# Performance work log

Hardware: AMD Instinct MI355X
Metric: run time of the kernel (lower is better)

The kernel has to match this reference:

```python
import jax, jax.numpy as jnp
from jax import lax

D_MODEL = 1024
BATCH = 4
SEQ = 4096
DEPTH = 2

GRID_W = 64
CTX_LEN = 256
EPS = 1e-6
ROPE_BASE = 10000.0

CONV_CH = 256
CONV_K = 31
RET_HEADS = 4
RET_DK = 64
RET_DV = 64
RET_CHUNK = 64
MLA_HEADS = 8
MLA_Q_RANK = 256
MLA_KV_RANK = 128
MLA_NOPE = 64
MLA_ROPE = 32
MLA_V = 64
D_MIX = CONV_CH + RET_HEADS * RET_DV + MLA_HEADS * MLA_V
PROJ_SIZES = (2 * CONV_CH, RET_HEADS * RET_DK, RET_HEADS * RET_DK, RET_HEADS * RET_DV, RET_HEADS * RET_DV,
              MLA_Q_RANK, MLA_KV_RANK, MLA_ROPE)
D_IN = 2 * CONV_CH + 2 * RET_HEADS * RET_DK + 2 * RET_HEADS * RET_DV + MLA_Q_RANK + MLA_KV_RANK + MLA_ROPE
D_FF = ((8 * D_MODEL // 3 + 255) // 256) * 256
ATTN_BLOCK = 128


def rmsnorm(x, g):
    xf = x.astype(jnp.float32)
    y = xf * lax.rsqrt(jnp.mean(xf * xf, axis=-1, keepdims=True) + EPS)
    return (y * g.astype(jnp.float32)).astype(x.dtype)


def layernorm(x, g, b):
    xf = x.astype(jnp.float32)
    mu = jnp.mean(xf, axis=-1, keepdims=True)
    var = jnp.mean(jnp.square(xf - mu), axis=-1, keepdims=True)
    y = (xf - mu) * lax.rsqrt(var + EPS)
    return (y * g.astype(jnp.float32) + b.astype(jnp.float32)).astype(x.dtype)


def modulate(h, shift, scale):
    return h * (1.0 + scale[:, None, :]) + shift[:, None, :]


def _rotate_half_axis(x, pos):
    f = x.shape[-1] // 2
    inv = ROPE_BASE ** (-jnp.arange(f, dtype=jnp.float32) / f)
    ang = pos.astype(jnp.float32)[:, None] * inv[None, :]
    cos = jnp.cos(ang)[None, :, None, :]
    sin = jnp.sin(ang)[None, :, None, :]
    xf = x.astype(jnp.float32)
    x1, x2 = xf[..., :f], xf[..., f:]
    return jnp.concatenate([x1 * cos - x2 * sin, x1 * sin + x2 * cos], axis=-1).astype(x.dtype)


def rope_2d(x, row, col):
    h = x.shape[-1] // 2
    return jnp.concatenate([_rotate_half_axis(x[..., :h], row), _rotate_half_axis(x[..., h:], col)], axis=-1)


def split_proj(p):
    B, T, _ = p.shape
    parts = []
    off = 0
    for s in PROJ_SIZES:
        parts.append(p[..., off:off + s])
        off += s
    a, q, k, v, g, cq, ckv, kr = parts
    q = q.reshape(B, T, RET_HEADS, RET_DK)
    k = k.reshape(B, T, RET_HEADS, RET_DK) * (RET_DK ** -0.5)
    v = v.reshape(B, T, RET_HEADS, RET_DV)
    return a, q, k, v, g, cq, ckv, kr


def conv_module(a, w_dw, b_dw, ln_g, ln_b):
    u, gt = jnp.split(a, 2, axis=-1)
    y = u * jax.nn.sigmoid(gt)
    y = lax.conv_general_dilated(y, w_dw[:, None, :], window_strides=(1,),
                                 padding=[(CONV_K // 2, CONV_K // 2)],
                                 dimension_numbers=('NWC', 'WIO', 'NWC'),
                                 feature_group_count=CONV_CH) + b_dw
    return jax.nn.silu(layernorm(y, ln_g, ln_b))


def retention_dir(q, k, v, log_g, s0, strict):
    B, T, H, DK = q.shape
    DV = v.shape[-1]
    C = RET_CHUNK
    N = T // C

    def chunks(t):
        return t.astype(jnp.float32).reshape(B, N, C, H, t.shape[-1]).transpose(1, 0, 3, 2, 4)

    qc, kc, vc = chunks(q), chunks(k), chunks(v)
    lg = log_g.astype(jnp.float32)[:, None]
    idx = jnp.arange(C, dtype=jnp.float32)
    diff = idx[:, None] - idx[None, :]
    mask = (diff > 0) if strict else (diff >= 0)
    dmat = jnp.where(mask[None], jnp.exp(lg[:, :, None] * jnp.maximum(diff, 0.0)[None]), 0.0)
    xi = jnp.exp(lg * (idx + 1.0))[:, :, None]
    zeta = jnp.exp(lg * (C - 1.0 - idx))[:, :, None]
    g_chunk = jnp.exp(lg * C)[:, :, None]

    def step(s, inp):
        qi, ki, vi = inp
        inner = jnp.einsum('bhcd,bhmd->bhcm', qi, ki) * dmat
        o = jnp.einsum('bhcm,bhmv->bhcv', inner, vi) + jnp.einsum('bhcd,bhdv->bhcv', qi, s) * xi
        s = s * g_chunk + jnp.einsum('bhmd,bhmv->bhdv', ki * zeta, vi)
        return s, o

    s, o = lax.scan(step, s0, (qc, kc, vc))
    o = o.transpose(1, 0, 3, 2, 4).reshape(B, T, H, DV)
    return o, s


def retention_bidir(q, k, v, log_g, s_fwd, s_bwd):
    o_f, sf = retention_dir(q, k, v, log_g[0], s_fwd, False)
    o_b, sb = retention_dir(q[:, ::-1], k[:, ::-1], v[:, ::-1], log_g[1], s_bwd, True)
    return o_f + o_b[:, ::-1], sf, sb


def retention_final_states(k, v, log_g):
    T = k.shape[1]
    pos = jnp.arange(T, dtype=jnp.float32)
    lg = log_g.astype(jnp.float32)
    wf = jnp.exp(lg[0][None, :] * (T - 1.0 - pos)[:, None])
    wb = jnp.exp(lg[1][None, :] * pos[:, None])
    kf = k.astype(jnp.float32)
    vf = v.astype(jnp.float32)
    sf = jnp.einsum('bthd,th,bthv->bhdv', kf, wf, vf)
    sb = jnp.einsum('bthd,th,bthv->bhdv', kf, wb, vf)
    return sf, sb


def head_groupnorm(o, g):
    B, T, H, DV = o.shape
    mu = jnp.mean(o, axis=-1, keepdims=True)
    var = jnp.mean(jnp.square(o - mu), axis=-1, keepdims=True)
    y = ((o - mu) * lax.rsqrt(var + EPS)).reshape(B, T, H * DV)
    return y * g.astype(jnp.float32)


def mla_q(cq, q_norm_g, w_uq, row, col):
    B, T, _ = cq.shape
    q = (rmsnorm(cq, q_norm_g) @ w_uq).reshape(B, T, MLA_HEADS, MLA_NOPE + MLA_ROPE)
    q_nope, q_rope = q[..., :MLA_NOPE], q[..., MLA_NOPE:]
    if row is not None:
        q_rope = rope_2d(q_rope, row, col)
    return jnp.concatenate([q_nope, q_rope], axis=-1)


def mla_kv(ckv, kr, kv_norm_g, w_ukv, row, col):
    B, T, _ = ckv.shape
    kv = (rmsnorm(ckv, kv_norm_g) @ w_ukv).reshape(B, T, MLA_HEADS, MLA_NOPE + MLA_V)
    k_nope, v = kv[..., :MLA_NOPE], kv[..., MLA_NOPE:]
    kr = kr[:, :, None, :]
    if row is not None:
        kr = rope_2d(kr, row, col)
    k = jnp.concatenate([k_nope, jnp.broadcast_to(kr, (B, T, MLA_HEADS, MLA_ROPE))], axis=-1)
    return k, v


def block_attention(q, k, v):
    B, T, H, dq = q.shape
    dv = v.shape[-1]
    nb = T // ATTN_BLOCK
    scale = dq ** -0.5
    qb = q.reshape(B, nb, ATTN_BLOCK, H, dq).transpose(1, 0, 2, 3, 4)

    def one(qi):
        s = jnp.einsum('bqhd,bkhd->bhqk', qi, k).astype(jnp.float32) * scale
        p = jax.nn.softmax(s, axis=-1).astype(v.dtype)
        return jnp.einsum('bhqk,bkhd->bqhd', p, v)

    o = lax.map(one, qb)
    return o.transpose(1, 0, 2, 3, 4).reshape(B, T, H * dv)


def mixer_out(a, o_ret, g, att, conv_w, conv_b, conv_ln_g, conv_ln_b, ret_gn_g, w_out):
    y_conv = conv_module(a, conv_w, conv_b, conv_ln_g, conv_ln_b)
    y_ret = head_groupnorm(o_ret, ret_gn_g).astype(g.dtype) * jax.nn.silu(g)
    return jnp.concatenate([y_conv, y_ret, att], axis=-1) @ w_out


def swiglu(h, w1, w2):
    u, gt = jnp.split(h @ w1, 2, axis=-1)
    return (jax.nn.silu(gt) * u) @ w2


def setup_inputs(seed: int = 0) -> dict:
    key = jax.random.key(seed)
    ks = iter(jax.random.split(key, 32))
    L = DEPTH

    def nrm(shape, scale):
        return jax.random.normal(next(ks), shape, jnp.float32) * scale

    def gain(n):
        return 1.0 + nrm((L, n), 0.02)

    base = jnp.log1p(-jnp.power(2.0, -5.0 - jnp.arange(RET_HEADS, dtype=jnp.float32)))
    return {
        "x": nrm((BATCH, SEQ, D_MODEL), 1.0),
        "c": nrm((BATCH, D_MODEL), 1.0),
        "ctx": nrm((BATCH, CTX_LEN, D_MODEL), 1.0),
        "c_ctx": nrm((D_MODEL,), 1.0),
        "mod_w": nrm((L, D_MODEL, 6 * D_MODEL), 0.5 * D_MODEL ** -0.5),
        "mod_b": nrm((L, 6 * D_MODEL), 0.02),
        "pre1_g": gain(D_MODEL),
        "post1_g": gain(D_MODEL),
        "pre2_g": gain(D_MODEL),
        "post2_g": gain(D_MODEL),
        "w_in": nrm((L, D_MODEL, D_IN), D_MODEL ** -0.5),
        "conv_w": nrm((L, CONV_K, CONV_CH), CONV_K ** -0.5),
        "conv_b": nrm((L, CONV_CH), 0.02),
        "conv_ln_g": gain(CONV_CH),
        "conv_ln_b": nrm((L, CONV_CH), 0.02),
        "ret_log_decay": base[None, None, :] * jnp.exp(nrm((L, 2, RET_HEADS), 0.1)),
        "ret_gn_g": gain(RET_HEADS * RET_DV),
        "mla_q_norm_g": gain(MLA_Q_RANK),
        "mla_w_uq": nrm((L, MLA_Q_RANK, MLA_HEADS * (MLA_NOPE + MLA_ROPE)), MLA_Q_RANK ** -0.5),
        "mla_kv_norm_g": gain(MLA_KV_RANK),
        "mla_w_ukv": nrm((L, MLA_KV_RANK, MLA_HEADS * (MLA_NOPE + MLA_V)), MLA_KV_RANK ** -0.5),
        "w_out": nrm((L, D_MIX, D_MODEL), D_MIX ** -0.5),
        "ffn_w_in": nrm((L, D_MODEL, 2 * D_FF), D_MODEL ** -0.5),
        "ffn_w_out": nrm((L, D_FF, D_MODEL), D_FF ** -0.5),
    }


def reference(x, c, ctx, c_ctx, mod_w, mod_b, pre1_g, post1_g, pre2_g, post2_g, w_in, conv_w, conv_b,
              conv_ln_g, conv_ln_b, ret_log_decay, ret_gn_g, mla_q_norm_g, mla_w_uq, mla_kv_norm_g, mla_w_ukv,
              w_out, ffn_w_in, ffn_w_out):
    B, T, _ = x.shape
    ROWS = T // GRID_W
    row = jnp.repeat(jnp.arange(ROWS, dtype=jnp.int32), GRID_W)
    col = jnp.tile(jnp.arange(GRID_W, dtype=jnp.int32), ROWS)
    xc = ctx
    for l in range(DEPTH):
        last = l == DEPTH - 1
        sh1, sc1, g1, sh2, sc2, g2 = jnp.split(jax.nn.silu(c) @ mod_w[l] + mod_b[l], 6, axis=-1)
        csh1, csc1, cg1, csh2, csc2, cg2 = jnp.split(jax.nn.silu(c_ctx)[None] @ mod_w[l] + mod_b[l], 6, axis=-1)

        pl = modulate(rmsnorm(x, pre1_g[l]), sh1, sc1) @ w_in[l]
        pc = modulate(rmsnorm(xc, pre1_g[l]), csh1, csc1) @ w_in[l]
        aL, qL, kL, vL, gL, cqL, ckvL, krL = split_proj(pl)
        aC, qC, kC, vC, gC, cqC, ckvC, krC = split_proj(pc)

        lgd = ret_log_decay[l]
        if last:
            sf, sb = retention_final_states(kC, vC, lgd)
        else:
            zeros = jnp.zeros((B, RET_HEADS, RET_DK, RET_DV), jnp.float32)
            oC_ret, sf, sb = retention_bidir(qC, kC, vC, lgd, zeros, zeros)
        oL_ret, _, _ = retention_bidir(rope_2d(qL, row, col), rope_2d(kL, row, col), vL, lgd, sf, sb)

        kmC, vmC = mla_kv(ckvC, krC, mla_kv_norm_g[l], mla_w_ukv[l], None, None)
        kmL, vmL = mla_kv(ckvL, krL, mla_kv_norm_g[l], mla_w_ukv[l], row, col)
        qmL = mla_q(cqL, mla_q_norm_g[l], mla_w_uq[l], row, col)
        attL = block_attention(qmL, jnp.concatenate([kmC, kmL], axis=1), jnp.concatenate([vmC, vmL], axis=1))

        yL = mixer_out(aL, oL_ret, gL, attL, conv_w[l], conv_b[l], conv_ln_g[l], conv_ln_b[l], ret_gn_g[l], w_out[l])
        x = x + g1[:, None, :] * rmsnorm(yL, post1_g[l])
        if not last:
            qmC = mla_q(cqC, mla_q_norm_g[l], mla_w_uq[l], None, None)
            attC = block_attention(qmC, kmC, vmC)
            yC = mixer_out(aC, oC_ret, gC, attC, conv_w[l], conv_b[l], conv_ln_g[l], conv_ln_b[l], ret_gn_g[l], w_out[l])
            xc = xc + cg1[:, None, :] * rmsnorm(yC, post1_g[l])

        hL = swiglu(modulate(rmsnorm(x, pre2_g[l]), sh2, sc2), ffn_w_in[l], ffn_w_out[l])
        x = x + g2[:, None, :] * rmsnorm(hL, post2_g[l])
        if not last:
            hC = swiglu(modulate(rmsnorm(xc, pre2_g[l]), csh2, csc2), ffn_w_in[l], ffn_w_out[l])
            xc = xc + cg2[:, None, :] * rmsnorm(hC, post2_g[l])
    return x
```

## Files before the change

kernel.hip:

```cpp
#include <hip/hip_runtime.h>
#include <hip/hip_cooperative_groups.h>
#include <stdint.h>
#include <cstdio>
namespace cg = cooperative_groups;

typedef unsigned short bf16_t;
typedef __attribute__((ext_vector_type(8))) short bf16x8;
typedef __attribute__((ext_vector_type(16))) float f32x16;
typedef __attribute__((ext_vector_type(4))) unsigned u32x4;

#define DEV __device__ __forceinline__
#define MFMA(a, b, c) __builtin_amdgcn_mfma_f32_32x32x16_bf16((a), (b), (c), 0, 0, 0)

constexpr int DM = 1024;
constexpr int NB = 4;
constexpr int SEQ = 4096;
constexpr int CTXL = 256;
constexpr int NL = NB * SEQ;
constexpr int NC = NB * CTXL;
constexpr int MR = NL + NC;
constexpr int DIN = 1952;
constexpr int PST = 2048;
constexpr int DFF = 2816;
constexpr int SKV = CTXL + SEQ;
constexpr float EPSF = 1e-6f;

constexpr size_t WT_WIN = 0;
constexpr size_t WT_WOUT = WT_WIN + (size_t)2048 * 1024 * 2;
constexpr size_t WT_FIN = WT_WOUT + (size_t)1024 * 1024 * 2;
constexpr size_t WT_FOUT = WT_FIN + (size_t)5632 * 1024 * 2;
constexpr size_t WT_UQ = WT_FOUT + (size_t)1024 * 2816 * 2;
constexpr size_t WT_UKV = WT_UQ + (size_t)1024 * 256 * 2;
constexpr size_t OFF_MODV = WT_UKV + (size_t)1024 * 128 * 2;
constexpr size_t OFF_TAB16 = OFF_MODV + (size_t)2 * 5 * 6144 * 4;
constexpr size_t OFF_TAB8 = OFF_TAB16 + (size_t)64 * 16 * 8;
constexpr size_t OFF_XC = OFF_TAB8 + (size_t)64 * 8 * 8;
constexpr size_t OFF_R1 = OFF_XC + (size_t)NC * DM * 4;
constexpr size_t OFF_P = OFF_R1;
constexpr size_t OFF_KTF = OFF_P + (size_t)MR * PST * 2;
constexpr size_t OFF_KTB = OFF_KTF + (size_t)256 * MR * 2;
constexpr size_t OFF_VRT = OFF_KTB + (size_t)256 * MR * 2;
constexpr size_t OFF_ACT = OFF_R1;
constexpr size_t R1_SIZE = (size_t)MR * DFF * 2;
constexpr size_t OFF_R2 = OFF_R1 + R1_SIZE;
constexpr size_t OFF_ST = OFF_R2;
constexpr size_t OFF_QM = OFF_ST + (size_t)2 * 4 * 4 * 68 * 4096 * 2;
constexpr size_t OFF_QC = OFF_QM + (size_t)NB * 8 * SEQ * 96 * 2;
constexpr size_t OFF_KM = OFF_QC + (size_t)NB * 8 * CTXL * 96 * 2;
constexpr size_t OFF_VT = OFF_KM + (size_t)NB * 8 * SKV * 96 * 2;
constexpr size_t R2_SIZE = (OFF_VT + (size_t)NB * 8 * 64 * SKV * 2) - OFF_R2;
constexpr size_t OFF_Y = OFF_R2;
constexpr size_t OFF_ABUF = OFF_R2 + (size_t)MR * DM * 2;
constexpr size_t OFF_UBUF = OFF_ABUF;
static_assert((size_t)2 * 4 * 4 * 68 * 4096 * 4 <= (size_t)MR * DM * 2, "UBUF");
constexpr size_t OFF_CAT = OFF_R2 + R2_SIZE;
constexpr size_t WS_TOTAL = OFF_CAT + (size_t)MR * DM * 2;
static_assert(OFF_VRT + (size_t)256 * MR * 2 <= OFF_R1 + R1_SIZE, "R1 overflow");
static_assert(OFF_ABUF + (size_t)MR * DM * 2 <= OFF_R2 + R2_SIZE, "R2 overflow");
constexpr size_t OFF_BAR = WS_TOTAL;
constexpr size_t OFF_RSP = OFF_BAR + 16384;
static_assert(OFF_RSP + (size_t)MR * 12 * 4 <= (size_t)256 * 1024 * 1024, "ws overflow");

struct Params {
  const float *x, *c, *ctx, *c_ctx, *mod_w, *mod_b, *pre1_g, *post1_g, *pre2_g, *post2_g, *w_in, *conv_w, *conv_b,
      *conv_ln_g, *conv_ln_b, *ret_log_decay, *ret_gn_g, *mla_q_norm_g, *mla_w_uq, *mla_kv_norm_g, *mla_w_ukv, *w_out,
      *ffn_w_in, *ffn_w_out;
  float* out;
  unsigned char* ws;
  int ph_lo, ph_hi;
};

typedef __bf16 bf16v2_t __attribute__((ext_vector_type(2)));
typedef float f32v2_t __attribute__((ext_vector_type(2)));
DEV unsigned cvtpk(float lo, float hi) {
  f32v2_t v = {lo, hi};
  bf16v2_t b = __builtin_convertvector(v, bf16v2_t);
  return __builtin_bit_cast(unsigned, b);
}
DEV int otid() {
  int t;
  asm volatile("v_mov_b32 %0, %1" : "=v"(t) : "v"((int)threadIdx.x));
  return t;
}
DEV float bf2f(bf16_t u) { return __uint_as_float(((unsigned)u) << 16); }
DEV float bflo(unsigned u) { return __uint_as_float(u << 16); }
DEV float bfhi(unsigned u) { return __uint_as_float(u & 0xffff0000u); }
DEV float siluf(float x) { return x / (1.f + __expf(-x)); }
DEV float wave_sum(float v) {
  v += __shfl_xor(v, 32);
  v += __shfl_xor(v, 16);
  v += __shfl_xor(v, 8);
  v += __shfl_xor(v, 4);
  v += __shfl_xor(v, 2);
  v += __shfl_xor(v, 1);
  return v;
}
DEV int nloc(int reg, int hh) { return (reg & 3) + 8 * (reg >> 2) + 4 * hh; }
DEV void zero16(f32x16& a) {
#pragma unroll
  for (int i = 0; i < 16; i++) a[i] = 0.f;
}

DEV void gemm_main(const bf16_t* __restrict__ A, int lda, const bf16_t* __restrict__ Bt, int ldb, int nk, int m0,
                   int n0, unsigned char* smem, f32x16 (&acc)[2][2]) {
  const int tid = otid(), lane = tid & 63, w = tid >> 6;
  const int wm = w & 1, wn = w >> 1, r = lane & 31, hh = lane >> 5;
  const int lc = tid & 7, lr = tid >> 3;
  const bf16_t* ga = A + (size_t)(m0 + lr) * lda + lc * 8;
  const bf16_t* gb = Bt + (size_t)(n0 + lr) * ldb + lc * 8;
  const size_t sa32 = (size_t)32 * lda, sb32 = (size_t)32 * ldb;
  uint4 xa0, xa1, xa2, xa3, xb0, xb1, xb2, xb3;
  uint4 ya0, ya1, ya2, ya3, yb0, yb1, yb2, yb3;
#define GLOAD(P, ko)                                  \
  P##a0 = *(const uint4*)(ga + (ko));                 \
  P##a1 = *(const uint4*)(ga + sa32 + (ko));          \
  P##a2 = *(const uint4*)(ga + 2 * sa32 + (ko));      \
  P##a3 = *(const uint4*)(ga + 3 * sa32 + (ko));      \
  P##b0 = *(const uint4*)(gb + (ko));                 \
  P##b1 = *(const uint4*)(gb + sb32 + (ko));          \
  P##b2 = *(const uint4*)(gb + 2 * sb32 + (ko));      \
  P##b3 = *(const uint4*)(gb + 3 * sb32 + (ko));
#define LWRITE(P, buf)                                              \
  *(uint4*)(smem + (buf) * 16384 + wofs) = P##a0;                   \
  *(uint4*)(smem + (buf) * 16384 + wofs + 4096) = P##a1;            \
  *(uint4*)(smem + (buf) * 16384 + wofs + 8192) = P##a2;            \
  *(uint4*)(smem + (buf) * 16384 + wofs + 12288) = P##a3;           \
  *(uint4*)(smem + 32768 + (buf) * 16384 + wofs) = P##b0;           \
  *(uint4*)(smem + 32768 + (buf) * 16384 + wofs + 4096) = P##b1;    \
  *(uint4*)(smem + 32768 + (buf) * 16384 + wofs + 8192) = P##b2;    \
  *(uint4*)(smem + 32768 + (buf) * 16384 + wofs + 12288) = P##b3;
#define FRAG(s, A0, A1, B0, B1)                                   \
  {                                                               \
    const int ch = ((2 * (s) + hh) ^ rsw) << 4;                   \
    A0 = *(const bf16x8*)(cB + aoff + ch);                        \
    A1 = *(const bf16x8*)(cB + aoff + 4096 + ch);                 \
    B0 = *(const bf16x8*)(cA + boff + ch);                        \
    B1 = *(const bf16x8*)(cA + boff + 4096 + ch);                 \
  }
#define MM(A0, A1, B0, B1)                \
  acc[0][0] = MFMA(A0, B0, acc[0][0]);    \
  acc[0][1] = MFMA(A0, B1, acc[0][1]);    \
  acc[1][0] = MFMA(A1, B0, acc[1][0]);    \
  acc[1][1] = MFMA(A1, B1, acc[1][1]);
#define COMPUTE(buf)                                              \
  {                                                               \
    const unsigned char* cA = smem + (buf) * 16384;               \
    const unsigned char* cB = smem + 32768 + (buf) * 16384;       \
    bf16x8 pa0, pa1, pb0, pb1, qa0, qa1, qb0, qb1;                \
    FRAG(0, pa0, pa1, pb0, pb1)                                   \
    FRAG(1, qa0, qa1, qb0, qb1)                                   \
    MM(pa0, pa1, pb0, pb1)                                        \
    FRAG(2, pa0, pa1, pb0, pb1)                                   \
    MM(qa0, qa1, qb0, qb1)                                        \
    FRAG(3, qa0, qa1, qb0, qb1)                                   \
    MM(pa0, pa1, pb0, pb1)                                        \
    MM(qa0, qa1, qb0, qb1)                                        \
    __builtin_amdgcn_sched_group_barrier(0x100, 8, 0);            \
    __builtin_amdgcn_sched_group_barrier(0x008, 4, 0);            \
    __builtin_amdgcn_sched_group_barrier(0x100, 4, 0);            \
    __builtin_amdgcn_sched_group_barrier(0x008, 4, 0);            \
    __builtin_amdgcn_sched_group_barrier(0x100, 4, 0);            \
    __builtin_amdgcn_sched_group_barrier(0x008, 8, 0);            \
  }
  const int wofs = lr * 128 + ((lc ^ ((lr >> 1) & 7)) << 4);
  const int rsw = (r >> 1) & 7;
  const int aoff = (wn * 64 + r) * 128;
  const int boff = (wm * 64 + r) * 128;
  GLOAD(y, 0)
  GLOAD(x, 64)
  LWRITE(y, 0)
#pragma unroll
  for (int ni = 0; ni < 2; ni++)
#pragma unroll
    for (int mi = 0; mi < 2; mi++) zero16(acc[ni][mi]);
  __syncthreads();
  for (int kt = 0; kt < nk; kt += 2) {
    if (kt + 2 < nk) { GLOAD(y, (kt + 2) * 64) }
    __builtin_amdgcn_sched_barrier(0);
    __builtin_amdgcn_s_setprio(1);
    COMPUTE(0)
    __builtin_amdgcn_s_setprio(0);
    __builtin_amdgcn_sched_barrier(0);
    LWRITE(x, 1)
    __syncthreads();
    if (kt + 3 < nk) { GLOAD(x, (kt + 3) * 64) }
    __builtin_amdgcn_sched_barrier(0);
    __builtin_amdgcn_s_setprio(1);
    COMPUTE(1)
    __builtin_amdgcn_s_setprio(0);
    __builtin_amdgcn_sched_barrier(0);
    if (kt + 2 < nk) { LWRITE(y, 0) }
    __syncthreads();
  }
#undef GLOAD
#undef LWRITE
#undef COMPUTE
#undef FRAG
#undef MM
}

DEV void store4(bf16_t* dst, float a, float b, float c, float d) {
  uint2 v;
  v.x = cvtpk(a, b);
  v.y = cvtpk(c, d);
  *(uint2*)dst = v;
}

DEV void epi_plain(f32x16 (&acc)[2][2], bf16_t* C, int ldc, int m0, int n0, unsigned char* smem) {
  const int tid = otid(), lane = tid & 63, w = tid >> 6;
  const int wm = w & 1, wn = w >> 1, r = lane & 31, hh = lane >> 5;
#pragma unroll
  for (int ni = 0; ni < 2; ni++)
#pragma unroll
    for (int mi = 0; mi < 2; mi++) {
      unsigned char* dst = smem + (wm * 64 + mi * 32 + r) * 272 + (wn * 64 + ni * 32 + 4 * hh) * 2;
#pragma unroll
      for (int q = 0; q < 4; q++) {
        uint2 v;
        v.x = cvtpk(acc[ni][mi][4 * q], acc[ni][mi][4 * q + 1]);
        v.y = cvtpk(acc[ni][mi][4 * q + 2], acc[ni][mi][4 * q + 3]);
        *(uint2*)(dst + 16 * q) = v;
      }
    }
  __syncthreads();
#pragma unroll
  for (int i = 0; i < 8; i++) {
    const int idx = tid + 256 * i;
    const int row = idx >> 4, ch = idx & 15;
    const uint4 v = *(const uint4*)(smem + row * 272 + ch * 16);
    *(uint4*)(C + (size_t)(m0 + row) * ldc + n0 + ch * 8) = v;
  }
  __syncthreads();
}

DEV void epi_swiglu(f32x16 (&acc)[2][2], bf16_t* Act, int m0, int n0, unsigned char* smem) {
  const int tid = otid(), lane = tid & 63, w = tid >> 6;
  const int wm = w & 1, wn = w >> 1, r = lane & 31, hh = lane >> 5;
#pragma unroll
  for (int mi = 0; mi < 2; mi++) {
    unsigned char* dst = smem + (wm * 64 + mi * 32 + r) * 144 + (wn * 32 + 4 * hh) * 2;
#pragma unroll
    for (int q = 0; q < 4; q++) {
      float o[4];
#pragma unroll
      for (int e = 0; e < 4; e++) o[e] = siluf(acc[1][mi][4 * q + e]) * acc[0][mi][4 * q + e];
      uint2 v;
      v.x = cvtpk(o[0], o[1]);
      v.y = cvtpk(o[2], o[3]);
      *(uint2*)(dst + 16 * q) = v;
    }
  }
  __syncthreads();
#pragma unroll
  for (int i = 0; i < 4; i++) {
    const int idx = tid + 256 * i;
    const int row = idx >> 3, ch = idx & 7;
    const uint4 v = *(const uint4*)(smem + row * 144 + ch * 16);
    *(uint4*)(Act + (size_t)(m0 + row) * DFF + (n0 >> 1) + ch * 8) = v;
  }
  __syncthreads();
}

DEV void stage_rowmajor(f32x16 (&acc)[2][2], unsigned char* smem) {
  const int lane = otid() & 63, w = otid() >> 6;
  const int wm = w & 1, wn = w >> 1, r = lane & 31, hh = lane >> 5;
#pragma unroll
  for (int ni = 0; ni < 2; ni++)
#pragma unroll
    for (int mi = 0; mi < 2; mi++) {
      unsigned char* dst = smem + (wm * 64 + mi * 32 + r) * 272 + (wn * 64 + ni * 32 + 4 * hh) * 2;
#pragma unroll
      for (int q = 0; q < 4; q++) {
        uint2 v;
        v.x = cvtpk(acc[ni][mi][4 * q], acc[ni][mi][4 * q + 1]);
        v.y = cvtpk(acc[ni][mi][4 * q + 2], acc[ni][mi][4 * q + 3]);
        *(uint2*)(dst + 16 * q) = v;
      }
    }
}
DEV void stage_transposed(f32x16 (&acc)[2][2], float sc0, float sc1, unsigned char* smem) {
  const int lane = otid() & 63, w = otid() >> 6;
  const int wm = w & 1, wn = w >> 1, r = lane & 31, hh = lane >> 5;
#pragma unroll
  for (int ni = 0; ni < 2; ni++)
#pragma unroll
    for (int mi = 0; mi < 2; mi++) {
      const float sc = mi ? sc1 : sc0;
      unsigned char* dst = smem + (wn * 64 + ni * 32 + 4 * hh) * 272 + (wm * 64 + mi * 32 + r) * 2;
#pragma unroll
      for (int rg = 0; rg < 16; rg += 2) {
        const unsigned u = cvtpk(acc[ni][mi][rg] * sc, acc[ni][mi][rg + 1] * sc);
        const int o0 = ((rg & 3) + 8 * (rg >> 2)) * 272;
        *(bf16_t*)(dst + o0) = (bf16_t)(u & 0xffff);
        *(bf16_t*)(dst + o0 + 272) = (bf16_t)(u >> 16);
      }
    }
}
DEV void flush_tile(bf16_t* dst, size_t ld, unsigned char* smem) {
  const int tid = otid();
#pragma unroll
  for (int i = 0; i < 8; i++) {
    const int idx = tid + 256 * i;
    const int row = idx >> 4, ch = idx & 15;
    const uint4 v = *(const uint4*)(smem + row * 272 + ch * 16);
    *(uint4*)(dst + (size_t)row * ld + ch * 8) = v;
  }
}

DEV void epi_win(const Params& p, int l, f32x16 (&acc)[2][2], int m0, int n0, unsigned char* smem) {
  const int lane = otid() & 63, w = otid() >> 6;
  const int wm = w & 1, wn = w >> 1, r = lane & 31, hh = lane >> 5;
  bf16_t* P = (bf16_t*)(p.ws + OFF_P);
  const float2* tab16 = (const float2*)(p.ws + OFF_TAB16);
// ... 578 lines not shown
    const int j = TP - t;
    if (j >= 0 && j <= 30) acc[t] += wj[j] * gv;
  }
}
template <int TP>
DEV void conv_all(float (&acc)[32], const float (&wj)[31], const float* glu, int c) {
  if constexpr (TP < 62) {
    conv_acc<TP>(acc, wj, glu[TP * 256 + c]);
    conv_all<TP + 1>(acc, wj, glu, c);
  }
}

DEV void conv_task(const Params& p, int l, int ct, unsigned char* smem) {
  const int tid = otid(), lane = tid & 63, w = tid >> 6;
  const int c = tid;
  const int rowbase = ct * 32;
  int s0, s1;
  if (rowbase < NL) { s0 = rowbase & ~4095; s1 = s0 + 4096; } else { s0 = NL + ((rowbase - NL) & ~255); s1 = s0 + 256; }
  const bf16_t* P = (const bf16_t*)(p.ws + OFF_P);
  bf16_t* CAT = (bf16_t*)(p.ws + OFF_CAT);
  float* glu = (float*)smem;
  uint4 uu[8], gg[8];
#pragma unroll
  for (int i = 0; i < 8; i++) {
    int idx = tid + 256 * i;
    idx = idx < 62 * 32 ? idx : 62 * 32 - 1;
    const int tp = idx >> 5, ch = idx & 31;
    const int row = rowbase - 15 + tp;
    const int rc = row < s0 ? s0 : (row >= s1 ? s1 - 1 : row);
    uu[i] = *(const uint4*)(P + (size_t)rc * PST + ch * 8);
    gg[i] = *(const uint4*)(P + (size_t)rc * PST + 256 + ch * 8);
  }
#pragma unroll
  for (int i = 0; i < 8; i++) {
    const int idx = tid + 256 * i;
    const int tp = idx >> 5, ch = idx & 31;
    const int row = rowbase - 15 + tp;
    const bool valid = (row >= s0) && (row < s1);
    const float vm = valid ? 1.f : 0.f;
    float4 o0, o1;
    o0.x = vm * bflo(uu[i].x) / (1.f + __expf(-bflo(gg[i].x)));
    o0.y = vm * bfhi(uu[i].x) / (1.f + __expf(-bfhi(gg[i].x)));
    o0.z = vm * bflo(uu[i].y) / (1.f + __expf(-bflo(gg[i].y)));
    o0.w = vm * bfhi(uu[i].y) / (1.f + __expf(-bfhi(gg[i].y)));
    o1.x = vm * bflo(uu[i].z) / (1.f + __expf(-bflo(gg[i].z)));
    o1.y = vm * bfhi(uu[i].z) / (1.f + __expf(-bfhi(gg[i].z)));
    o1.z = vm * bflo(uu[i].w) / (1.f + __expf(-bflo(gg[i].w)));
    o1.w = vm * bfhi(uu[i].w) / (1.f + __expf(-bfhi(gg[i].w)));
    if (idx < 62 * 32) {
      *(float4*)(glu + tp * 256 + ch * 8) = o0;
      *(float4*)(glu + tp * 256 + ch * 8 + 4) = o1;
    }
  }
  float wj[31];
#pragma unroll
  for (int j = 0; j < 31; j++) wj[j] = p.conv_w[(size_t)(l * 31 + j) * 256 + c];
  float acc[32];
#pragma unroll
  for (int t = 0; t < 32; t++) acc[t] = 0.f;
  __syncthreads();
  conv_all<0>(acc, wj, glu, c);
  __syncthreads();
  float* yb = (float*)smem;
  const float bias = p.conv_b[l * 256 + c];
#pragma unroll
  for (int t = 0; t < 32; t++) yb[t * 256 + c] = acc[t] + bias;
  __syncthreads();
  const float4 lg = *(const float4*)(p.conv_ln_g + l * 256 + lane * 4);
  const float4 lb = *(const float4*)(p.conv_ln_b + l * 256 + lane * 4);
#pragma unroll
  for (int i = 0; i < 8; i++) {
    const int t = w * 8 + i;
    const float4 v = *(const float4*)(yb + t * 256 + lane * 4);
    const float mu = wave_sum(v.x + v.y + v.z + v.w) * (1.f / 256.f);
    const float a0 = v.x - mu, a1 = v.y - mu, a2 = v.z - mu, a3 = v.w - mu;
    const float var = wave_sum(a0 * a0 + a1 * a1 + a2 * a2 + a3 * a3) * (1.f / 256.f);
    const float rstd = rsqrtf(var + EPSF);
    store4(CAT + (size_t)(rowbase + t) * DM + lane * 4, siluf(a0 * rstd * lg.x + lb.x), siluf(a1 * rstd * lg.y + lb.y),
           siluf(a2 * rstd * lg.z + lb.z), siluf(a3 * rstd * lg.w + lb.w));
  }
  __syncthreads();
}

DEV void row_phase(const Params& p, int nrows, const float* xs_lat, const float* xs_ctx, const bf16_t* Y,
                   const float* post_g, const float* modL, int gate_chunk, float* xd_lat, float* xd_ctx,
                   const float* pre_g, const float* modN, int sh_chunk, int sc_chunk, bf16_t* Abuf) {
  const int lane = otid() & 63, w = otid() >> 6;
  for (int pr = blockIdx.x * 4 + w; pr < (nrows >> 1); pr += gridDim.x * 4) {
    const int m = pr * 2;
    const int mb = m < NL ? (m >> 12) : 4;
    const float* xs = m < NL ? xs_lat + (size_t)m * DM : xs_ctx + (size_t)(m - NL) * DM;
    float4 xv[2][4];
#pragma unroll
    for (int u = 0; u < 2; u++)
#pragma unroll
      for (int i = 0; i < 4; i++) xv[u][i] = *(const float4*)(xs + (size_t)u * DM + lane * 4 + 256 * i);
    float4 pgv[4], gtv[4], prg[4], shv[4], scv[4];
    if (pre_g) {
#pragma unroll
      for (int i = 0; i < 4; i++) {
        const int col = lane * 4 + 256 * i;
        prg[i] = *(const float4*)(pre_g + col);
        shv[i] = *(const float4*)(modN + (size_t)mb * 6144 + sh_chunk * 1024 + col);
        scv[i] = *(const float4*)(modN + (size_t)mb * 6144 + sc_chunk * 1024 + col);
      }
    }
    if (Y) {
      uint2 yu[2][4];
#pragma unroll
      for (int u = 0; u < 2; u++)
#pragma unroll
        for (int i = 0; i < 4; i++) yu[u][i] = *(const uint2*)(Y + (size_t)(m + u) * DM + lane * 4 + 256 * i);
#pragma unroll
      for (int i = 0; i < 4; i++) {
        const int col = lane * 4 + 256 * i;
        pgv[i] = *(const float4*)(post_g + col);
        gtv[i] = *(const float4*)(modL + (size_t)mb * 6144 + gate_chunk * 1024 + col);
      }
      float4 yv[2][4];
      float ss[2] = {0.f, 0.f};
#pragma unroll
      for (int u = 0; u < 2; u++)
#pragma unroll
        for (int i = 0; i < 4; i++) {
          const uint2 q = yu[u][i];
          yv[u][i] = make_float4(bflo(q.x), bfhi(q.x), bflo(q.y), bfhi(q.y));
          ss[u] += yv[u][i].x * yv[u][i].x + yv[u][i].y * yv[u][i].y + yv[u][i].z * yv[u][i].z + yv[u][i].w * yv[u][i].w;
        }
      ss[0] = wave_sum(ss[0]);
      ss[1] = wave_sum(ss[1]);
#pragma unroll
      for (int u = 0; u < 2; u++) {
        const float rsy = rsqrtf(ss[u] * (1.f / 1024.f) + EPSF);
#pragma unroll
        for (int i = 0; i < 4; i++) {
          const float4 pg = pgv[i];
          const float4 gt = gtv[i];
          xv[u][i].x += gt.x * (yv[u][i].x * rsy * pg.x);
          xv[u][i].y += gt.y * (yv[u][i].y * rsy * pg.y);
          xv[u][i].z += gt.z * (yv[u][i].z * rsy * pg.z);
          xv[u][i].w += gt.w * (yv[u][i].w * rsy * pg.w);
        }
      }
    }
    if (xd_lat) {
      float* xd = m < NL ? xd_lat + (size_t)m * DM : xd_ctx + (size_t)(m - NL) * DM;
#pragma unroll
      for (int u = 0; u < 2; u++)
#pragma unroll
        for (int i = 0; i < 4; i++) *(float4*)(xd + (size_t)u * DM + lane * 4 + 256 * i) = xv[u][i];
    }
    if (pre_g) {
      float ss[2] = {0.f, 0.f};
#pragma unroll
      for (int u = 0; u < 2; u++)
#pragma unroll
        for (int i = 0; i < 4; i++)
          ss[u] += xv[u][i].x * xv[u][i].x + xv[u][i].y * xv[u][i].y + xv[u][i].z * xv[u][i].z + xv[u][i].w * xv[u][i].w;
      ss[0] = wave_sum(ss[0]);
      ss[1] = wave_sum(ss[1]);
#pragma unroll
      for (int u = 0; u < 2; u++) {
        const float rs = rsqrtf(ss[u] * (1.f / 1024.f) + EPSF);
#pragma unroll
        for (int i = 0; i < 4; i++) {
          const int col = lane * 4 + 256 * i;
          const float4 g = prg[i];
          const float4 sh = shv[i];
          const float4 sc = scv[i];
          store4(Abuf + (size_t)(m + u) * DM + col, xv[u][i].x * rs * g.x * (1.f + sc.x) + sh.x,
                 xv[u][i].y * rs * g.y * (1.f + sc.y) + sh.y, xv[u][i].z * rs * g.z * (1.f + sc.z) + sh.z,
// ... 149 lines not shown
    modv[(size_t)(l * 5 + mb) * 6144 + col0 + cc] = s + p.mod_b[l * 6144 + col0 + cc];
  }
  __syncthreads();
}

DEV void tab_task(const Params& p) {
  float2* tab16 = (float2*)(p.ws + OFF_TAB16);
  float2* tab8 = (float2*)(p.ws + OFF_TAB8);
  for (int i = otid(); i < 1024 + 512; i += 256) {
    if (i < 1024) {
      const int pos = i >> 4, f = i & 15;
      const float inv = __builtin_amdgcn_exp2f(-(float)f * (13.287712379549449f / 16.f));
      const float ang = (float)pos * inv;
      tab16[i] = make_float2(__cosf(ang), __sinf(ang));
    } else {
      const int ii = i - 1024;
      const int pos = ii >> 3, f = ii & 7;
      const float inv = __builtin_amdgcn_exp2f(-(float)f * (13.287712379549449f / 8.f));
      const float ang = (float)pos * inv;
      tab8[ii] = make_float2(__cosf(ang), __sinf(ang));
    }
  }
}


#define XB_TMO      128
#define XB_XCNT(j)  (256  + 64 * (j))
#define XB_XSUB(j)  (1280 + 64 * (j))
#define XB_XGEN(j)  (2304 + 64 * (j))
#define XB_TOP      3328
#define XB_TOPGEN   3392
#define XCD_BAR_WORDS 3456
#define XB_SPIN_CAP (1u << 20)
DEV unsigned xb_ld(unsigned* p) { return __hip_atomic_load(p, __ATOMIC_RELAXED, __HIP_MEMORY_SCOPE_AGENT); }
DEV unsigned xb_add(unsigned* p, unsigned v) { return __hip_atomic_fetch_add(p, v, __ATOMIC_RELAXED, __HIP_MEMORY_SCOPE_AGENT); }
DEV unsigned xb_xcc_id() { return (unsigned)__builtin_amdgcn_s_getreg((3 << 11) | 20) & 0xFu; }
#define XB_SPIN(cond, bar) do { unsigned _sp = 0; while (cond) { __builtin_amdgcn_s_sleep(1); \
    if ((++_sp & 255u) == 0u) { if (xb_ld(&(bar)[XB_TMO])) break; if (_sp > XB_SPIN_CAP) { atomicAdd(&(bar)[XB_TMO], 1u); break; } } } } while (0)
struct XcdBarrier { unsigned* bar; unsigned x; unsigned nloc, nx; };
DEV void xcd_barrier_complete(unsigned* bar, unsigned x, unsigned& nloc, unsigned& nx) {
  const unsigned G = gridDim.x * gridDim.y * gridDim.z;
  unsigned sum, cnt, mine, sp = 0u;
  for (;;) {
    sum = 0u; cnt = 0u; mine = 0u;
#pragma unroll
    for (unsigned j = 0; j < 16; ++j) { const unsigned c = xb_ld(&bar[XB_XCNT(j)]); sum += c; cnt += (c > 0u) ? 1u : 0u; mine = (j == x) ? c : mine; }
    if (sum == G) break;
    __builtin_amdgcn_s_sleep(1);
    if ((++sp & 255u) == 0u) { if (xb_ld(&bar[XB_TMO])) break; if (sp > XB_SPIN_CAP) { atomicAdd(&bar[XB_TMO], 1u); break; } }
  }
  nloc = mine > 0u ? mine : 1u; nx = cnt > 0u ? cnt : 1u;
}
DEV void xcd_barrier(XcdBarrier& b) {
  asm volatile("s_waitcnt vmcnt(0)" ::: "memory");
  __syncthreads();
  if (otid() == 0) {
    unsigned* bar = b.bar;
    __builtin_amdgcn_s_waitcnt(0);
    if (b.nloc == 0u) xcd_barrier_complete(bar, b.x, b.nloc, b.nx);
    const unsigned nloc = b.nloc, nx = b.nx;
    const unsigned old = xb_add(&bar[XB_XSUB(b.x)], 1u);
    const unsigned gen = old / nloc;
    if (old + 1u == (gen + 1u) * nloc) {
      __builtin_amdgcn_fence(__ATOMIC_RELEASE, "agent");
      asm volatile("s_waitcnt vmcnt(0)" ::: "memory");
      const unsigned og = xb_add(&bar[XB_TOP], 1u);
      const unsigned tg = og / nx;
      if (og + 1u == (tg + 1u) * nx) xb_add(&bar[XB_TOPGEN], 1u);
      else XB_SPIN(xb_ld(&bar[XB_TOPGEN]) == tg, bar);
      __builtin_amdgcn_fence(__ATOMIC_ACQUIRE, "agent");
      xb_add(&bar[XB_XGEN(b.x)], 1u);
      asm volatile("s_waitcnt vmcnt(0)" ::: "memory");
    } else {
      XB_SPIN(xb_ld(&bar[XB_XGEN(b.x)]) == gen, bar);
      __builtin_amdgcn_fence(__ATOMIC_ACQUIRE, "agent");
      asm volatile("s_waitcnt vmcnt(0)" ::: "memory");
    }
  }
  b.nloc = __builtin_amdgcn_readfirstlane(b.nloc);
  b.nx = __builtin_amdgcn_readfirstlane(b.nx);
  __syncthreads();
}

constexpr int ATT_QT = 1;
constexpr int ATT_QB = 128 * ATT_QT;

DEV void run_phase(const Params& pin, int ph, unsigned char* smem) {
  Params p = pin;
  {
    size_t zoff;
    asm volatile("s_mov_b64 %0, 0" : "=s"(zoff));
    p.ws = pin.ws + zoff;
  }
  const int bid = blockIdx.x, nb = gridDim.x;
  float* modv = (float*)(p.ws + OFF_MODV);
  float* XC = (float*)(p.ws + OFF_XC);
  bf16_t* ABUF = (bf16_t*)(p.ws + OFF_ABUF);
  bf16_t* YB = (bf16_t*)(p.ws + OFF_Y);
  if (ph == 0) {
    const int total = WSET_N0 + 192 + 1;
    for (int t = bid; t < total; t += nb) {
      if (t < 192) mod_task(p, t, smem);
      else if (t == 192) tab_task(p);
      else wconv_set(p, 0, t - 193, smem);
    }
    return;
  }
  if (ph == 1) {
    row_phase(p, MR, p.x, p.ctx, nullptr, nullptr, nullptr, 0, nullptr, nullptr, p.pre1_g, modv, 0, 1, ABUF);
    return;
  }
  const int l = (ph - 2) / 10;
  int k = (ph - 2) % 10;
  if (k == 2) { ret_scan_elem(p, l); return; }
  if (k > 2) k -= 1;
  const bool last = (l == 1);
  const int MT_ALL = MR / 128, MT_ACT = last ? NL / 128 : MR / 128;
  switch (k) {
    case 0: {
      const int total = MT_ALL * 16;
      for (int t = bid; t < total; t += nb) {
        const int mt = t % MT_ALL, nt = t / MT_ALL;
        f32x16 acc[2][2];
        gemm_main(ABUF, DM, (const bf16_t*)(p.ws + WT_WIN), DM, 16, mt * 128, nt * 128, smem, acc);
        epi_win(p, l, acc, mt * 128, nt * 128, smem);
      }
      wconv_tail(p, last ? 4 : 1, last ? WSET_N4 : WSET_N1, total, smem);
    } break;
    case 1: {
      const int nconv = (last ? NL : MR) / 32;
      const int nloc_t = 4 * 68 * 4;
      const int total = nloc_t + nconv;
      for (int t = bid; t < total; t += nb) {
        if (t < nloc_t) ret_local_task(p, (t >> 2) & 3, t >> 4, t & 3);
        else conv_task(p, l, t - nloc_t, smem);
      }
    } break;
    case 2: {
      const int nq = MT_ACT * 8, nkv = MT_ALL * 8;
      const int nret = (last ? 64 : 68) * 4 * 2;
      const int total = nq + nkv + nret;
      for (int t = bid; t < total; t += nb) {
        if (t < nq) mla_q_tile(p, t % MT_ACT, t / MT_ACT, smem);
        else if (t < nq + nkv) { const int u = t - nq; mla_kv_tile(p, u % MT_ALL, u / MT_ALL, smem); }
        else {
          const int u = t - nq - nkv;
          const int hp = u & 1, bb = (u >> 1) & 3, cc = u >> 3;
          ret_out_task(p, l, bb, last ? cc + 4 : cc, hp);
        }
      }
    } break;
    case 3: {
      const int nlat = 32 * (SEQ / ATT_QB);
      const int nctx = last ? 0 : 32 * (CTXL / ATT_QB);
      const int total = nlat + nctx;
      for (int t = bid; t < total; t += nb) {
        if (t < nlat) {
          const int bh = t % 32, qb = t / 32;
          attn_task<ATT_QT>(p, bh >> 3, bh & 7, qb * ATT_QB, false, SKV, smem);
        } else {
          const int u = t - nlat;
          const int bh = u % 32, qb = u / 32;
          attn_task<ATT_QT>(p, bh >> 3, bh & 7, qb * ATT_QB, true, CTXL, smem);
        }
      }
    } break;
    case 4: {
      const int total = MT_ACT * 8;
      for (int t = bid; t < total; t += nb) {
        const int mt = t % MT_ACT, nt = t / MT_ACT;
        f32x16 acc[2][2];
        gemm_main((const bf16_t*)(p.ws + OFF_CAT), DM, (const bf16_t*)(p.ws + WT_WOUT), DM, 16, mt * 128, nt * 128, smem, acc);
        epi_plain(acc, YB, DM, mt * 128, nt * 128, smem);
      }
      if (!last) wconv_tail(p, 2, WSET_N2, total, smem);
    } break;
    case 5: {
      const float* ml = modv + (size_t)l * 5 * 6144;
      row_phase(p, last ? NL : MR, l == 0 ? p.x : p.out, l == 0 ? p.ctx : XC, YB, p.post1_g + l * DM, ml, 2, p.out, XC,
                p.pre2_g + l * DM, ml, 3, 4, ABUF);
    } break;
    case 6: {
      const int total = MT_ACT * 44;
      for (int t = bid; t < total; t += nb) {
        const int mt = t % MT_ACT, nt = t / MT_ACT;
        f32x16 acc[2][2];
        gemm_main(ABUF, DM, (const bf16_t*)(p.ws + WT_FIN), DM, 16, mt * 128, nt * 128, smem, acc);
        epi_swiglu(acc, (bf16_t*)(p.ws + OFF_ACT), mt * 128, nt * 128, smem);
      }
    } break;
    case 7: {
      const int total = MT_ACT * 8;
      for (int t = bid; t < total; t += nb) {
        const int mt = t % MT_ACT, nt = t / MT_ACT;
        f32x16 acc[2][2];
        gemm_main((const bf16_t*)(p.ws + OFF_ACT), DFF, (const bf16_t*)(p.ws + WT_FOUT), DFF, 44, mt * 128, nt * 128, smem, acc);
        epi_plain(acc, YB, DM, mt * 128, nt * 128, smem);
      }
      if (!last) wconv_tail(p, 3, WSET_N3, total, smem);
    } break;
    case 8: {
      const float* ml = modv + (size_t)l * 5 * 6144;
      if (!last) {
        const float* mn = modv + (size_t)(l + 1) * 5 * 6144;
        row_phase(p, MR, p.out, XC, YB, p.post2_g + l * DM, ml, 5, p.out, XC, p.pre1_g + (l + 1) * DM, mn, 0, 1, ABUF);
      } else {
        row_phase(p, NL, p.out, XC, YB, p.post2_g + l * DM, ml, 5, p.out, XC, nullptr, nullptr, 0, 0, nullptr);
      }
    } break;
  }
}

__global__ void __launch_bounds__(256, 2) mega_kernel(Params p) {
  __shared__ __attribute__((aligned(16))) unsigned char smem[65536];
  XcdBarrier xb;
  xb.bar = (unsigned*)(p.ws + OFF_BAR);
  xb.x = xb_xcc_id();
  xb.nloc = 0u;
  xb.nx = 0u;
  if (threadIdx.x == 0) (void)xb_add(&xb.bar[XB_XCNT(xb.x)], 1u);
  for (int ph = p.ph_lo; ph < p.ph_hi; ph++) {
    run_phase(p, ph, smem);
    if (ph + 1 < p.ph_hi) xcd_barrier(xb);
  }
}

extern "C" void kernel_launch(void* const* d_in, const int* in_sizes, int n_in, void* d_out, int out_size, void* d_ws,
                              size_t ws_size, hipStream_t stream) {
  static int grid_blocks = 0;
  if (!grid_blocks) {
    int dev = 0, cus = 0, per_cu = 0;
    hipGetDevice(&dev);
    hipDeviceGetAttribute(&cus, hipDeviceAttributeMultiprocessorCount, dev);
    hipOccupancyMaxActiveBlocksPerMultiprocessor(&per_cu, mega_kernel, 256, 0);
    if (per_cu > 2) per_cu = 2;
    if (per_cu < 1) per_cu = 1;
    grid_blocks = cus * per_cu;
  }
  Params p{};
  const float** pp = (const float**)&p;
  for (int i = 0; i < 24; i++) pp[i] = (const float*)d_in[i];
  p.out = (float*)d_out;
  p.ws = (unsigned char*)d_ws;
#ifndef SPLIT_LAUNCH
#define SPLIT_LAUNCH 0
#endif
#if SPLIT_LAUNCH
  for (int ph = 0; ph < 22; ph++) {
    p.ph_lo = ph;
    p.ph_hi = ph + 1;
    void* args[] = {&p};
    hipError_t e = hipLaunchCooperativeKernel((void*)mega_kernel, dim3(grid_blocks), dim3(256), args, 0, stream);
    if (e != hipSuccess) fprintf(stderr, "cooperative launch failed: %s (grid %d)\n", hipGetErrorString(e), grid_blocks);
  }
#else
  p.ph_lo = 0;
  p.ph_hi = 22;
  hipMemsetAsync((unsigned char*)d_ws + OFF_BAR, 0, XCD_BAR_WORDS * 4, stream);
  void* args[] = {&p};
  hipError_t e = hipLaunchCooperativeKernel((void*)mega_kernel, dim3(grid_blocks), dim3(256), args, 0, stream);
  if (e != hipSuccess) fprintf(stderr, "cooperative launch failed: %s (grid %d)\n", hipGetErrorString(e), grid_blocks);
#endif
}
```

Before: 2.020 ms.

## Fuse output-projection GEMMs with residual row phases via per-tile group counters

The w_out and FFN-out GEMM phases now write their tiles with write-through stores. Each row tile's eight N-blocks then synchronise on a per-tile atomic counter, and the blocks immediately run the residual/norm row_phase for their slice of rows. This removes two grid-wide barriers and the separate row phases per layer, and keeps the Y tile hot in cache. In exchange it adds spin-wait counters with a timeout break, a fixed mapping of blocks to tiles that only applies when the grid is a multiple of 64, and extra memset work for the counters.

```diff
diff --git a/kernel.hip b/kernel.hip
--- a/kernel.hip
+++ b/kernel.hip
@@ -58,7 +58,9 @@
 static_assert(OFF_VRT + (size_t)256 * MR * 2 <= OFF_R1 + R1_SIZE, "R1 overflow");
 static_assert(OFF_ABUF + (size_t)MR * DM * 2 <= OFF_R2 + R2_SIZE, "R2 overflow");
 constexpr size_t OFF_BAR = WS_TOTAL;
-constexpr size_t OFF_RSP = OFF_BAR + 16384;
+constexpr int TILE_CNT_WORDS = 4 * 136 * 64;
+constexpr size_t OFF_RSP = OFF_BAR + 163840;
+static_assert((size_t)(3456 + TILE_CNT_WORDS) * 4 <= 163840, "counter region");
 static_assert(OFF_RSP + (size_t)MR * 12 * 4 <= (size_t)256 * 1024 * 1024, "ws overflow");
 
 struct Params {
@@ -206,6 +208,7 @@
   *(uint2*)dst = v;
 }
 
+template <bool WT>
 DEV void epi_plain(f32x16 (&acc)[2][2], bf16_t* C, int ldc, int m0, int n0, unsigned char* smem) {
   const int tid = otid(), lane = tid & 63, w = tid >> 6;
   const int wm = w & 1, wn = w >> 1, r = lane & 31, hh = lane >> 5;
@@ -227,8 +230,13 @@
   for (int i = 0; i < 8; i++) {
     const int idx = tid + 256 * i;
     const int row = idx >> 4, ch = idx & 15;
-    const uint4 v = *(const uint4*)(smem + row * 272 + ch * 16);
-    *(uint4*)(C + (size_t)(m0 + row) * ldc + n0 + ch * 8) = v;
+    const u32x4 v = *(const u32x4*)(smem + row * 272 + ch * 16);
+    bf16_t* gp = C + (size_t)(m0 + row) * ldc + n0 + ch * 8;
+    if (WT) {
+      asm volatile("global_store_dwordx4 %0, %1, off sc1\n\ts_nop 1" ::"v"(gp), "v"(v) : "memory");
+    } else {
+      *(u32x4*)gp = v;
+    }
   }
   __syncthreads();
 }
@@ -973,11 +981,11 @@
   __syncthreads();
 }
 
-DEV void row_phase(const Params& p, int nrows, const float* xs_lat, const float* xs_ctx, const bf16_t* Y,
+DEV void row_phase(const Params& p, int pr0, int pr_end, int pr_stride, const float* xs_lat, const float* xs_ctx, const bf16_t* Y,
                    const float* post_g, const float* modL, int gate_chunk, float* xd_lat, float* xd_ctx,
                    const float* pre_g, const float* modN, int sh_chunk, int sc_chunk, bf16_t* Abuf) {
   const int lane = otid() & 63, w = otid() >> 6;
-  for (int pr = blockIdx.x * 4 + w; pr < (nrows >> 1); pr += gridDim.x * 4) {
+  for (int pr = pr0 + w; pr < pr_end; pr += pr_stride) {
     const int m = pr * 2;
     const int mb = m < NL ? (m >> 12) : 4;
     const float* xs = m < NL ? xs_lat + (size_t)m * DM : xs_ctx + (size_t)(m - NL) * DM;
@@ -1293,6 +1301,22 @@
   __syncthreads();
 }
 
+DEV void tile_group_sync(unsigned* cnt) {
+  asm volatile("s_waitcnt vmcnt(0)" ::: "memory");
+  __syncthreads();
+  if (otid() == 0) {
+    (void)xb_add(cnt, 1u);
+    unsigned sp = 0u;
+    while (xb_ld(cnt) < 8u) {
+      __builtin_amdgcn_s_sleep(1);
+      if (++sp > (1u << 22)) break;
+    }
+    __builtin_amdgcn_fence(__ATOMIC_ACQUIRE, "agent");
+    asm volatile("s_waitcnt vmcnt(0)" ::: "memory");
+  }
+  __syncthreads();
+}
+
 constexpr int ATT_QT = 1;
 constexpr int ATT_QB = 128 * ATT_QT;
 
@@ -1318,7 +1342,7 @@
     return;
   }
   if (ph == 1) {
-    row_phase(p, MR, p.x, p.ctx, nullptr, nullptr, nullptr, 0, nullptr, nullptr, p.pre1_g, modv, 0, 1, ABUF);
+    row_phase(p, bid * 4, MR >> 1, nb * 4, p.x, p.ctx, nullptr, nullptr, nullptr, 0, nullptr, nullptr, p.pre1_g, modv, 0, 1, ABUF);
     return;
   }
   const int l = (ph - 2) / 10;
@@ -1326,6 +1350,7 @@
   if (k == 2) { ret_scan_elem(p, l); return; }
   if (k > 2) k -= 1;
   const bool last = (l == 1);
+  const bool fused = (nb & 63) == 0;
   const int MT_ALL = MR / 128, MT_ACT = last ? NL / 128 : MR / 128;
   switch (k) {
     case 0: {
@@ -1378,18 +1403,34 @@
     } break;
     case 4: {
       const int total = MT_ACT * 8;
+      if (fused) {
+        const int G = nb >> 3, xx = bid & 7, jj = bid >> 3, nn = jj & 7, slot = jj >> 3;
+        unsigned* cnt = (unsigned*)(p.ws + OFF_BAR) + XCD_BAR_WORDS + (l * 2 + 0) * 136 * 64;
+        const float* ml = modv + (size_t)l * 5 * 6144;
+        for (int mt = slot * 8 + xx; mt < MT_ACT; mt += G) {
+          f32x16 acc[2][2];
+          gemm_main((const bf16_t*)(p.ws + OFF_CAT), DM, (const bf16_t*)(p.ws + WT_WOUT), DM, 16, mt * 128, nn * 128, smem, acc);
+          epi_plain<true>(acc, YB, DM, mt * 128, nn * 128, smem);
+          tile_group_sync(cnt + mt * 64);
+          const int prb = (mt * 128 + nn * 16) >> 1;
+          row_phase(p, prb, prb + 8, 4, l == 0 ? p.x : p.out, l == 0 ? p.ctx : XC, YB, p.post1_g + l * DM, ml, 2, p.out, XC,
+                    p.pre2_g + l * DM, ml, 3, 4, ABUF);
+        }
+        if (!last) wconv_tail(p, 2, WSET_N2, total, smem);
+        break;
+      }
       for (int t = bid; t < total; t += nb) {
         const int mt = t % MT_ACT, nt = t / MT_ACT;
         f32x16 acc[2][2];
         gemm_main((const bf16_t*)(p.ws + OFF_CAT), DM, (const bf16_t*)(p.ws + WT_WOUT), DM, 16, mt * 128, nt * 128, smem, acc);
-        epi_plain(acc, YB, DM, mt * 128, nt * 128, smem);
+        epi_plain<false>(acc, YB, DM, mt * 128, nt * 128, smem);
       }
       if (!last) wconv_tail(p, 2, WSET_N2, total, smem);
     } break;
     case 5: {
       const float* ml = modv + (size_t)l * 5 * 6144;
-      row_phase(p, last ? NL : MR, l == 0 ? p.x : p.out, l == 0 ? p.ctx : XC, YB, p.post1_g + l * DM, ml, 2, p.out, XC,
-                p.pre2_g + l * DM, ml, 3, 4, ABUF);
+      row_phase(p, bid * 4, (last ? NL : MR) >> 1, nb * 4, l == 0 ? p.x : p.out, l == 0 ? p.ctx : XC, YB, p.post1_g + l * DM, ml, 2,
+                p.out, XC, p.pre2_g + l * DM, ml, 3, 4, ABUF);
     } break;
     case 6: {
       const int total = MT_ACT * 44;
@@ -1402,11 +1443,28 @@
     } break;
     case 7: {
       const int total = MT_ACT * 8;
+      if (fused) {
+        const int G = nb >> 3, xx = bid & 7, jj = bid >> 3, nn = jj & 7, slot = jj >> 3;
+        unsigned* cnt = (unsigned*)(p.ws + OFF_BAR) + XCD_BAR_WORDS + (l * 2 + 1) * 136 * 64;
+        const float* ml = modv + (size_t)l * 5 * 6144;
+        const float* mn = modv + (size_t)(last ? l : l + 1) * 5 * 6144;
+        for (int mt = slot * 8 + xx; mt < MT_ACT; mt += G) {
+          f32x16 acc[2][2];
+          gemm_main((const bf16_t*)(p.ws + OFF_ACT), DFF, (const bf16_t*)(p.ws + WT_FOUT), DFF, 44, mt * 128, nn * 128, smem, acc);
+          epi_plain<true>(acc, YB, DM, mt * 128, nn * 128, smem);
+          tile_group_sync(cnt + mt * 64);
+          const int prb = (mt * 128 + nn * 16) >> 1;
+          if (!last) row_phase(p, prb, prb + 8, 4, p.out, XC, YB, p.post2_g + l * DM, ml, 5, p.out, XC, p.pre1_g + (l + 1) * DM, mn, 0, 1, ABUF);
+          else row_phase(p, prb, prb + 8, 4, p.out, XC, YB, p.post2_g + l * DM, ml, 5, p.out, XC, nullptr, nullptr, 0, 0, nullptr);
+        }
+        if (!last) wconv_tail(p, 3, WSET_N3, total, smem);
+        break;
+      }
       for (int t = bid; t < total; t += nb) {
         const int mt = t % MT_ACT, nt = t / MT_ACT;
         f32x16 acc[2][2];
         gemm_main((const bf16_t*)(p.ws + OFF_ACT), DFF, (const bf16_t*)(p.ws + WT_FOUT), DFF, 44, mt * 128, nt * 128, smem, acc);
-        epi_plain(acc, YB, DM, mt * 128, nt * 128, smem);
+        epi_plain<false>(acc, YB, DM, mt * 128, nt * 128, smem);
       }
       if (!last) wconv_tail(p, 3, WSET_N3, total, smem);
     } break;
@@ -1414,9 +1472,9 @@
       const float* ml = modv + (size_t)l * 5 * 6144;
       if (!last) {
         const float* mn = modv + (size_t)(l + 1) * 5 * 6144;
-        row_phase(p, MR, p.out, XC, YB, p.post2_g + l * DM, ml, 5, p.out, XC, p.pre1_g + (l + 1) * DM, mn, 0, 1, ABUF);
+        row_phase(p, bid * 4, MR >> 1, nb * 4, p.out, XC, YB, p.post2_g + l * DM, ml, 5, p.out, XC, p.pre1_g + (l + 1) * DM, mn, 0, 1, ABUF);
       } else {
-        row_phase(p, NL, p.out, XC, YB, p.post2_g + l * DM, ml, 5, p.out, XC, nullptr, nullptr, 0, 0, nullptr);
+        row_phase(p, bid * 4, NL >> 1, nb * 4, p.out, XC, YB, p.post2_g + l * DM, ml, 5, p.out, XC, nullptr, nullptr, 0, 0, nullptr);
       }
     } break;
   }
@@ -1430,9 +1488,14 @@
   xb.nloc = 0u;
   xb.nx = 0u;
   if (threadIdx.x == 0) (void)xb_add(&xb.bar[XB_XCNT(xb.x)], 1u);
+  const bool fused = (gridDim.x & 63) == 0;
   for (int ph = p.ph_lo; ph < p.ph_hi; ph++) {
+    if (fused && ph >= 2) {
+      const int kr = (ph - 2) % 10;
+      if (kr == 6 || kr == 9) continue;
+    }
     run_phase(p, ph, smem);
-    if (ph + 1 < p.ph_hi) xcd_barrier(xb);
+    if (ph + 1 < p.ph_hi && !(fused && ph == 20)) xcd_barrier(xb);
   }
 }
 
@@ -1467,7 +1530,7 @@
 #else
   p.ph_lo = 0;
   p.ph_hi = 22;
-  hipMemsetAsync((unsigned char*)d_ws + OFF_BAR, 0, XCD_BAR_WORDS * 4, stream);
+  hipMemsetAsync((unsigned char*)d_ws + OFF_BAR, 0, (XCD_BAR_WORDS + TILE_CNT_WORDS) * 4, stream);
   void* args[] = {&p};
   hipError_t e = hipLaunchCooperativeKernel((void*)mega_kernel, dim3(grid_blocks), dim3(256), args, 0, stream);
   if (e != hipSuccess) fprintf(stderr, "cooperative launch failed: %s (grid %d)\n", hipGetErrorString(e), grid_blocks);
```

After: 2.003 ms. Within noise of the previous version (-0.8%).
